# Optimization experiments

Measured on AMD Instinct MI355X. Metric: run time of the kernel, lower is better.

The kernel has to match this reference:

```python
import jax, jax.numpy as jnp
from jax import lax
import numpy as np

D_MODEL = 1024
BATCH = 16
SEQ = 4096
DEPTH = 2
DEC_BATCH = 32
DEC_SEQ = 64
PAST_LEN = 4096

CHUNK = 64
N_MIXERS = 2
N_POOL_LAYERS = (DEPTH + 1) // 2
N_GDN_LAYERS = DEPTH // 2
EPS = 1e-6

POOL_EXPAND = 2
POOL_WIDTH = POOL_EXPAND * D_MODEL
POOL_WINDOWS = (2, 4, 8, 16)
N_POOL_GROUPS = len(POOL_WINDOWS)
POOL_GROUP_DIM = POOL_WIDTH // N_POOL_GROUPS
POOL_BUF = max(POOL_WINDOWS) - 1

GDN_HEAD_DIM = 128
GDN_QK_HEADS = D_MODEL // GDN_HEAD_DIM
GDN_V_HEADS = 2 * GDN_QK_HEADS
GDN_KEY_DIM = GDN_QK_HEADS * GDN_HEAD_DIM
GDN_VALUE_DIM = GDN_V_HEADS * GDN_HEAD_DIM
GDN_CONV_DIM = 2 * GDN_KEY_DIM + GDN_VALUE_DIM
GDN_CONV_WIDTH = 4
GDN_IN_DIM = GDN_CONV_DIM + GDN_VALUE_DIM + 2 * GDN_V_HEADS


def _rmsnorm(x, gain):
    xf = x.astype(jnp.float32)
    r = lax.rsqrt(jnp.mean(xf * xf, axis=-1, keepdims=True) + EPS)
    return xf * r * gain.astype(jnp.float32)


def _l2norm(x):
    xf = x.astype(jnp.float32)
    return xf * lax.rsqrt(jnp.sum(xf * xf, axis=-1, keepdims=True) + EPS)


def _pool_mixer(h, buf, start, w_in, w_group, scale, w_out):
    bsz, seqlen, _ = h.shape
    proj = h @ w_in
    u, z = proj[..., :POOL_WIDTH], proj[..., POOL_WIDTH:]
    ext = jnp.concatenate([buf.astype(u.dtype), u], axis=1)
    cs = jnp.cumsum(ext.astype(jnp.float32), axis=1)
    cs = jnp.pad(cs, ((0, 0), (1, 0), (0, 0)))
    pos = (start + jnp.arange(seqlen)).astype(jnp.float32)
    p = POOL_BUF
    pooled = []
    for gi, w in enumerate(POOL_WINDOWS):
        lo, hi = gi * POOL_GROUP_DIM, (gi + 1) * POOL_GROUP_DIM
        wsum = cs[:, p + 1:p + 1 + seqlen, lo:hi] - cs[:, p + 1 - w:p + 1 - w + seqlen, lo:hi]
        cnt = jnp.minimum(pos + 1.0, float(w))
        pooled.append(wsum / cnt[None, :, None])
    pooled = jnp.concatenate(pooled, axis=-1)
    d = (pooled - u.astype(jnp.float32)).reshape(bsz, seqlen, N_POOL_GROUPS, POOL_GROUP_DIM)
    y = jnp.einsum('blgc,gcd->blgd', d, w_group.astype(jnp.float32)).reshape(bsz, seqlen, POOL_WIDTH)
    y = y * scale.astype(jnp.float32) * jax.nn.silu(z.astype(jnp.float32))
    out = y.astype(h.dtype) @ w_out
    return out, ext[:, -POOL_BUF:]


def _chunked_gated_delta(q, k, v, g, beta, s0):
    bsz, seqlen, nh, dk = q.shape
    dv = v.shape[-1]
    c = min(CHUNK, seqlen)
    n = seqlen // c
    f32 = jnp.float32

    def blk(t):
        return t.astype(f32).reshape(bsz, n, c, nh, t.shape[-1]).transpose(0, 3, 1, 2, 4)

    qb, kb_, vb = blk(q), blk(k), blk(v)
    gb = g.astype(f32).reshape(bsz, n, c, nh).transpose(0, 3, 1, 2)
    bb = beta.astype(f32).reshape(bsz, n, c, nh).transpose(0, 3, 1, 2)
    gc = jnp.cumsum(gb, axis=-1)
    idx = jnp.arange(c)
    incl = idx[:, None] >= idx[None, :]
    strict = idx[:, None] > idx[None, :]
    diff = gc[..., :, None] - gc[..., None, :]
    decay = jnp.where(incl, jnp.exp(jnp.where(incl, diff, 0.0)), 0.0)
    kbeta = kb_ * bb[..., None]
    lmat = jnp.where(strict, jnp.einsum('bhncd,bhnjd->bhncj', kbeta, kb_) * decay, 0.0)
    rhs = jnp.concatenate([vb * bb[..., None], kbeta * jnp.exp(gc)[..., None]], axis=-1)
    sol = lax.linalg.triangular_solve(lmat, rhs, left_side=True, lower=True, unit_diagonal=True)
    value, kcd = sol[..., :dv], sol[..., dv:]
    aqk = jnp.einsum('bhncd,bhnjd->bhncj', qb, kb_) * decay
    qdec = qb * jnp.exp(gc)[..., None]
    glast = gc[..., -1]
    kdec = kb_ * jnp.exp(glast[..., None] - gc)[..., None]
    xs = tuple(jnp.moveaxis(t, 2, 0) for t in (value, kcd, aqk, qdec, kdec, glast))

    def step(s, inp):
        val, kc, a, qd, kd, gl = inp
        v_new = val - jnp.einsum('bhcd,bhde->bhce', kc, s)
        o = jnp.einsum('bhcd,bhde->bhce', qd, s) + jnp.einsum('bhcj,bhje->bhce', a, v_new)
        s = s * jnp.exp(gl)[..., None, None] + jnp.einsum('bhcd,bhce->bhde', kd, v_new)
        return s, o

    s_fin, o = lax.scan(step, s0.astype(f32), xs)
    o = o.transpose(1, 0, 3, 2, 4).reshape(bsz, seqlen, nh, dv)
    return o, s_fin


def _gdn_mixer(h, conv_buf, s0, w_in, conv_w, a_log, dt_bias, norm_w, w_out):
    bsz, seqlen, _ = h.shape
    proj = h @ w_in
    o1 = GDN_CONV_DIM
    o2 = o1 + GDN_VALUE_DIM
    o3 = o2 + GDN_V_HEADS
    qkv, z, a, b = proj[..., :o1], proj[..., o1:o2], proj[..., o2:o3], proj[..., o3:]
    ext = jnp.concatenate([conv_buf.astype(qkv.dtype), qkv], axis=1)
    conv = ext[:, 0:seqlen] * conv_w[0]
    for t in range(1, GDN_CONV_WIDTH):
        conv = conv + ext[:, t:t + seqlen] * conv_w[t]
    conv = jax.nn.silu(conv)
    q = conv[..., :GDN_KEY_DIM].reshape(bsz, seqlen, GDN_QK_HEADS, GDN_HEAD_DIM)
    k = conv[..., GDN_KEY_DIM:2 * GDN_KEY_DIM].reshape(bsz, seqlen, GDN_QK_HEADS, GDN_HEAD_DIM)
    v = conv[..., 2 * GDN_KEY_DIM:].reshape(bsz, seqlen, GDN_V_HEADS, GDN_HEAD_DIM)
    rep = GDN_V_HEADS // GDN_QK_HEADS
    q = jnp.repeat(_l2norm(q) * GDN_HEAD_DIM ** -0.5, rep, axis=2)
    k = jnp.repeat(_l2norm(k), rep, axis=2)
    beta = jax.nn.sigmoid(b.astype(jnp.float32))
    g = -jnp.exp(a_log.astype(jnp.float32)) * jax.nn.softplus(a.astype(jnp.float32) + dt_bias.astype(jnp.float32))
    o, s_new = _chunked_gated_delta(q, k, v, g, beta, s0)
    zg = jax.nn.silu(z.astype(jnp.float32)).reshape(bsz, seqlen, GDN_V_HEADS, GDN_HEAD_DIM)
    o = _rmsnorm(o, norm_w) * zg
    out = o.reshape(bsz, seqlen, GDN_VALUE_DIM).astype(h.dtype) @ w_out
    return out, ext[:, -(GDN_CONV_WIDTH - 1):], s_new


def _trunk(x, c, pool_bufs, conv_bufs, rec_states, start,
           norm_gain, ada_w, ada_b, pool_w_in, pool_w_group, pool_scale, pool_w_out,
           gdn_w_in, gdn_conv_w, gdn_a_log, gdn_dt_bias, gdn_norm_w, gdn_w_out, final_gain):
    new_pool, new_conv, new_rec = [], [], []
    for i in range(DEPTH):
        mod = jax.nn.silu(c) @ ada_w[i] + ada_b[i]
        shift, scale, gate = jnp.split(mod, 3, axis=-1)
        h = (_rmsnorm(x, norm_gain[i]) * (1.0 + scale[:, None, :]) + shift[:, None, :]).astype(x.dtype)
        j = i // N_MIXERS
        if i % N_MIXERS == 0:
            out, buf = _pool_mixer(h, pool_bufs[j], start, pool_w_in[j], pool_w_group[j],
                                   pool_scale[j], pool_w_out[j])
            new_pool.append(buf)
        else:
            out, cbuf, s_new = _gdn_mixer(h, conv_bufs[j], rec_states[j], gdn_w_in[j], gdn_conv_w[j],
                                          gdn_a_log[j], gdn_dt_bias[j], gdn_norm_w[j], gdn_w_out[j])
            new_conv.append(cbuf)
            new_rec.append(s_new)
        x = x + gate[:, None, :] * out
    y = _rmsnorm(x, final_gain).astype(x.dtype)
    return y, jnp.stack(new_pool), jnp.stack(new_conv), jnp.stack(new_rec)


def setup_inputs(seed: int = 0) -> dict:
    key = jax.random.key(seed)
    ks = jax.random.split(key, 24)
    f32 = jnp.float32

    def nrm(k, shape, s):
        return jax.random.normal(k, shape, f32) * s

    dt = jnp.exp(jax.random.uniform(ks[17], (N_GDN_LAYERS, GDN_V_HEADS), f32, np.log(0.001), np.log(0.1)))
    return {
        'x_prompt': nrm(ks[0], (BATCH, SEQ, D_MODEL), 1.0),
        'x_sample': nrm(ks[1], (DEC_BATCH, DEC_SEQ, D_MODEL), 1.0),
        'c_prompt': nrm(ks[2], (BATCH, D_MODEL), 1.0),
        'c_sample': nrm(ks[3], (DEC_BATCH, D_MODEL), 1.0),
        'state_pool': nrm(ks[4], (N_POOL_LAYERS, DEC_BATCH, POOL_BUF, POOL_WIDTH), 1.0),
        'state_conv': nrm(ks[5], (N_GDN_LAYERS, DEC_BATCH, GDN_CONV_WIDTH - 1, GDN_CONV_DIM), 1.0),
        'state_rec': nrm(ks[6], (N_GDN_LAYERS, DEC_BATCH, GDN_V_HEADS, GDN_HEAD_DIM, GDN_HEAD_DIM), GDN_HEAD_DIM ** -0.5),
        'norm_gain': 1.0 + nrm(ks[7], (DEPTH, D_MODEL), 0.05),
        'ada_w': nrm(ks[8], (DEPTH, D_MODEL, 3 * D_MODEL), 0.5 * D_MODEL ** -0.5),
        'ada_b': nrm(ks[9], (DEPTH, 3 * D_MODEL), 0.02),
        'pool_w_in': nrm(ks[10], (N_POOL_LAYERS, D_MODEL, 2 * POOL_WIDTH), D_MODEL ** -0.5),
        'pool_w_group': nrm(ks[11], (N_POOL_LAYERS, N_POOL_GROUPS, POOL_GROUP_DIM, POOL_GROUP_DIM), POOL_GROUP_DIM ** -0.5),
        'pool_scale': 1.0 + nrm(ks[12], (N_POOL_LAYERS, POOL_WIDTH), 0.1),
        'pool_w_out': nrm(ks[13], (N_POOL_LAYERS, POOL_WIDTH, D_MODEL), POOL_WIDTH ** -0.5),
        'gdn_w_in': nrm(ks[14], (N_GDN_LAYERS, D_MODEL, GDN_IN_DIM), D_MODEL ** -0.5),
        'gdn_conv_w': nrm(ks[15], (N_GDN_LAYERS, GDN_CONV_WIDTH, GDN_CONV_DIM), 0.5),
        'gdn_a_log': jnp.log(jax.random.uniform(ks[16], (N_GDN_LAYERS, GDN_V_HEADS), f32, 1.0, 16.0)),
        'gdn_dt_bias': jnp.log(jnp.expm1(dt)),
        'gdn_norm_w': 1.0 + nrm(ks[18], (N_GDN_LAYERS, GDN_HEAD_DIM), 0.05),
        'gdn_w_out': nrm(ks[19], (N_GDN_LAYERS, GDN_VALUE_DIM, D_MODEL), GDN_VALUE_DIM ** -0.5),
        'final_gain': 1.0 + nrm(ks[20], (D_MODEL,), 0.05),
    }


def reference(x_prompt, x_sample, c_prompt, c_sample, state_pool, state_conv, state_rec,
              norm_gain, ada_w, ada_b, pool_w_in, pool_w_group, pool_scale, pool_w_out,
              gdn_w_in, gdn_conv_w, gdn_a_log, gdn_dt_bias, gdn_norm_w, gdn_w_out, final_gain):
    nb = x_prompt.shape[0]
    zero_pool = jnp.zeros((N_POOL_LAYERS, nb, POOL_BUF, POOL_WIDTH), x_prompt.dtype)
    zero_conv = jnp.zeros((N_GDN_LAYERS, nb, GDN_CONV_WIDTH - 1, GDN_CONV_DIM), x_prompt.dtype)
    zero_rec = jnp.zeros((N_GDN_LAYERS, nb, GDN_V_HEADS, GDN_HEAD_DIM, GDN_HEAD_DIM), jnp.float32)
    y_prompt, pool_p, conv_p, rec_p = _trunk(
        x_prompt, c_prompt, zero_pool, zero_conv, zero_rec, 0,
        norm_gain, ada_w, ada_b, pool_w_in, pool_w_group, pool_scale, pool_w_out,
        gdn_w_in, gdn_conv_w, gdn_a_log, gdn_dt_bias, gdn_norm_w, gdn_w_out, final_gain)
    y_sample, pool_s, conv_s, rec_s = _trunk(
        x_sample, c_sample, state_pool, state_conv, state_rec, PAST_LEN,
        norm_gain, ada_w, ada_b, pool_w_in, pool_w_group, pool_scale, pool_w_out,
        gdn_w_in, gdn_conv_w, gdn_a_log, gdn_dt_bias, gdn_norm_w, gdn_w_out, final_gain)
    return (y_prompt, y_sample, pool_p, conv_p, rec_p, pool_s, conv_s, rec_s)
```

## Files before the change

kernel.hip:

```cpp
#include <hip/hip_runtime.h>
#include <hip/hip_cooperative_groups.h>
#include <cstdio>
namespace cg = cooperative_groups;

#define LAS __attribute__((address_space(3)))
typedef unsigned short bf16_t;
typedef short bf16x8 __attribute__((ext_vector_type(8)));
typedef short bf16x4 __attribute__((ext_vector_type(4)));
typedef float f32x4 __attribute__((ext_vector_type(4)));
typedef unsigned u32x4 __attribute__((ext_vector_type(4)));
typedef unsigned u32x2 __attribute__((ext_vector_type(2)));

constexpr int DM = 1024, TP = 65536, TS = 2048, T = TP + TS, NSEQ = 48, NCHUNK = T / 64;
constexpr int NT = 512, LDS_BYTES = 147456;
constexpr float EPS = 1e-6f;

constexpr size_t SZ_BIG = (size_t)T * 2048 * 2;
constexpr size_t WS_W1T = 0;
constexpr size_t WS_WGT = WS_W1T + (size_t)4096 * 1024 * 2;
constexpr size_t WS_W2T = WS_WGT + (size_t)2048 * 512 * 2;
constexpr size_t WS_W3T = WS_W2T + (size_t)1024 * 2048 * 2;
constexpr size_t WS_W4T = WS_W3T + (size_t)6400 * 1024 * 2;
constexpr size_t WS_MOD = WS_W4T + (size_t)1024 * 2048 * 2;
constexpr size_t WS_AB = WS_MOD + (size_t)2 * 48 * 3072 * 4;
// ... 20 lines not shown
    const float* norm_gain; const float* ada_w; const float* ada_b;
    const float* pool_w_in; const float* pool_w_group; const float* pool_scale; const float* pool_w_out;
    const float* gdn_w_in; const float* gdn_conv_w; const float* gdn_a_log; const float* gdn_dt_bias; const float* gdn_norm_w; const float* gdn_w_out;
    const float* final_gain;
    float* out; unsigned char* ws;
};

__device__ __forceinline__ unsigned cvt_pk_bf16(float lo, float hi) { unsigned r; asm volatile("v_cvt_pk_bf16_f32 %0, %1, %2" : "=v"(r) : "v"(lo), "v"(hi)); return r; }
__device__ __forceinline__ float bf_lo(unsigned w) { return __uint_as_float(w << 16); }
__device__ __forceinline__ float bf_hi(unsigned w) { return __uint_as_float(w & 0xffff0000u); }
__device__ __forceinline__ float silu_f(float x) { return x * __builtin_amdgcn_rcpf(1.0f + __expf(-x)); }
__device__ __forceinline__ void unpack8(const u32x4 w, float (&f)[8]) { f[0] = bf_lo(w.x); f[1] = bf_hi(w.x); f[2] = bf_lo(w.y); f[3] = bf_hi(w.y); f[4] = bf_lo(w.z); f[5] = bf_hi(w.z); f[6] = bf_lo(w.w); f[7] = bf_hi(w.w); }
__device__ __forceinline__ u32x4 pack8(const float (&f)[8]) { u32x4 w; w.x = cvt_pk_bf16(f[0], f[1]); w.y = cvt_pk_bf16(f[2], f[3]); w.z = cvt_pk_bf16(f[4], f[5]); w.w = cvt_pk_bf16(f[6], f[7]); return w; }
__device__ __forceinline__ int seq_of_row(int row) { return row < TP ? (row >> 12) : 16 + ((row - TP) >> 6); }

namespace pg8 {
constexpr int BM = 256, BK = 64, HALF = 128, HTB = HALF * BK * 2, STAGE_BYTES = 8 * HTB, NXCD = 8, WGM = 8;
__device__ __forceinline__ int lds_byte(int r, int c) { const int st = (r >> 4) * 2 + (c >> 5), rr = r & 15, cc = c & 31, ob = rr * 64 + cc * 2; return st * 1024 + (ob ^ (((ob >> 9) & 1) << 5)); }
__device__ __forceinline__ void stage_rc(int b, int& R, int& C) { const int st = b / 1024, sb = b % 1024, swz = sb ^ (((sb >> 9) & 1) << 5); R = (st >> 1) * 16 + swz / 64; C = (st & 1) * 32 + (swz % 64) / 2; }
__device__ __forceinline__ int perm32(int rho) { const int n = rho >> 4, i = rho & 15; return 8 * (i >> 2) + 4 * n + (i & 3); }
struct Unit { int pm, pn; };
struct Gemm { const bf16_t* A; const bf16_t* Bt; int M, N, K, lda, ldb, a_grp_div; long a_gstride; };
struct StaticOrder {
    int nM, nN, nwg, G, c;
    __device__ void init(int M, int N, int G_, int c_) { nM = M / BM; nN = N / BM; nwg = nM * nN; G = G_; c = c_; }
    __device__ bool next(int i, Unit& u) const {
        const long L = (long)i * G + c; if (L >= nwg) return false;
        int wgid = (int)L; { const int q = nwg / NXCD, r = nwg % NXCD, xcd = wgid % NXCD, off = wgid / NXCD; wgid = (xcd < r ? xcd * (q + 1) : r * (q + 1) + (xcd - r) * q) + off; }
        const int nig = WGM * nN, gid = wgid / nig, fm = gid * WGM, gsz = (nM - fm) < WGM ? (nM - fm) : WGM;
        u.pm = fm + ((wgid % nig) % gsz); u.pn = (wgid % nig) / gsz; return true;
    }
};

template <class Epi>
__device__ __forceinline__ void gemm_phase(LAS unsigned char* lds, const Gemm g, const StaticOrder& S, const Epi& E) {
    const int tid = threadIdx.x, wid = __builtin_amdgcn_readfirstlane(tid >> 6), lane = tid & 63, wr = wid >> 2, wc = wid & 3, fr = lane & 15, fq = lane >> 4;
    const int K = g.K, nt = K / BK;
// ... 6 lines not shown
    const size_t tsA = 2 * hsA, tsB = 2 * hsB;
    const unsigned ldsw = (unsigned)wid * 1024u;
    const int aoff = lds_byte(wr * 64 + fr, fq * 8), boff = lds_byte(wc * 32 + fr, fq * 8);
#define PG8_SA(b, h) (((b) * 2 + (h)) * HTB)
#define PG8_SB(b, h) ((4 + (b) * 2 + (h)) * HTB)
#define PG8_STAGE(bufoff, gbase, voff) do { _Pragma("unroll") for (int _i = 0; _i < 2; ++_i) \
        __builtin_amdgcn_global_load_lds((const unsigned*)((const char*)(gbase) + (voff)[_i]), (LAS unsigned*)(lds + (bufoff) + ldsw + _i * 8192), 16, 0, 0); } while (0)
#define PG8_LDA(dst, b, h) do { _Pragma("unroll") for (int m = 0; m < 4; ++m) _Pragma("unroll") for (int k = 0; k < 2; ++k) dst[m][k] = *(const LAS bf16x8*)(lds + PG8_SA(b, h) + aoff + m * 2048 + k * 1024); } while (0)
#define PG8_LDB(dst, b, h) do { _Pragma("unroll") for (int n = 0; n < 2; ++n) _Pragma("unroll") for (int k = 0; k < 2; ++k) dst[n][k] = *(const LAS bf16x8*)(lds + PG8_SB(b, h) + boff + n * 2048 + k * 1024); } while (0)
#define PG8_MMA(ai, bj, At, Bt) do { __builtin_amdgcn_s_setprio(1); _Pragma("unroll") for (int m = 0; m < 4; ++m) _Pragma("unroll") for (int n = 0; n < 2; ++n) _Pragma("unroll") for (int k = 0; k < 2; ++k) \
        acc[ai][bj][m][n] = __builtin_amdgcn_mfma_f32_16x16x32_bf16(Bt[n][k], At[m][k], acc[ai][bj][m][n], 0, 0, 0); __builtin_amdgcn_s_setprio(0); } while (0)
#define PG8_WAIT_V(n) asm volatile("s_waitcnt vmcnt(" #n ")" ::: "memory")
#define PG8_WAIT_L(n) asm volatile("s_waitcnt lgkmcnt(" #n ")" ::: "memory")
#define PG8_BAR __builtin_amdgcn_s_barrier()
#define PG8_SCHED __builtin_amdgcn_sched_barrier(0)
#define PG8_APTR(u) ((const char*)g.A + (size_t)(u).pm * tsA + (g.a_grp_div ? (size_t)((u).pn / g.a_grp_div) * (size_t)g.a_gstride : (size_t)0))
#define PG8_BPTR(u) ((const char*)g.Bt + (size_t)(u).pn * tsB)
    Unit cur, nxt; int ui = 0;
    if (!S.next(0, cur)) return;
    f32x4 acc[2][2][4][2];
#pragma unroll
    for (int a = 0; a < 2; ++a)
#pragma unroll
        for (int b = 0; b < 2; ++b)
#pragma unroll
            for (int m = 0; m < 4; ++m)
#pragma unroll
                for (int n = 0; n < 2; ++n) acc[a][b][m][n] = (f32x4){0.f, 0.f, 0.f, 0.f};
    bf16x8 At[4][2], B0[2][2], B1[2][2];
    const char* cA = PG8_APTR(cur); const char* cB = PG8_BPTR(cur);
    PG8_STAGE(PG8_SB(0, 0), cB, voffB); PG8_STAGE(PG8_SA(0, 0), cA, voffA); PG8_STAGE(PG8_SB(0, 1), cB + hsB, voffB); PG8_STAGE(PG8_SA(0, 1), cA + hsA, voffA);
// ... 140 lines not shown
    bf16_t* QKV;
    __device__ __forceinline__ void operator()(const f32x4 (&acc)[2][2][4][2], const Unit& u, int wr, int wc, int fr, int fq) const {
        const int row0 = u.pm * BM + wr * 64 + fr; const int col0 = 2048 + u.pn * BM + wc * 32 + 8 * fq;
#pragma unroll
        for (int ai = 0; ai < 2; ++ai)
#pragma unroll
            for (int m = 0; m < 4; ++m) { bf16_t* rowp = QKV + (size_t)(row0 + ai * HALF + m * 16) * 4096 + col0;
#pragma unroll
                for (int bj = 0; bj < 2; ++bj) { const u32x4 o = *(const u32x4*)(rowp + bj * HALF); float of[8]; unpack8(o, of);
                    const f32x4 v0 = acc[ai][bj][m][0], v1 = acc[ai][bj][m][1];
                    u32x4 w; w.x = cvt_pk_bf16(of[0] * silu_f(v0[0]), of[1] * silu_f(v0[1])); w.y = cvt_pk_bf16(of[2] * silu_f(v0[2]), of[3] * silu_f(v0[3]));
                    w.z = cvt_pk_bf16(of[4] * silu_f(v1[0]), of[5] * silu_f(v1[1])); w.w = cvt_pk_bf16(of[6] * silu_f(v1[2]), of[7] * silu_f(v1[3]));
                    *(u32x4*)(rowp + bj * HALF) = w; } }
    }
};
}

__device__ void transpose_tile(const float* src, int ld_src, int k0, int ncol0, int ncols_valid, bf16_t* dst, int ld_dst, int dst_row0, float* tile) {
    const int tid = threadIdx.x;
    { const int r = tid >> 4, c4 = (tid & 15) * 4;
#pragma unroll
        for (int i = 0; i < 2; ++i) { const int row = r + 32 * i; f32x4 v = (f32x4){0.f, 0.f, 0.f, 0.f};
            if (ncol0 + c4 < ncols_valid) v = *(const f32x4*)(src + (size_t)(k0 + row) * ld_src + ncol0 + c4);
            tile[row * 65 + c4 + 0] = v[0]; tile[row * 65 + c4 + 1] = v[1]; tile[row * 65 + c4 + 2] = v[2]; tile[row * 65 + c4 + 3] = v[3]; } }
    __syncthreads();
    { const int n = tid >> 3, k8 = (tid & 7) * 8; float f[8];
#pragma unroll
        for (int j = 0; j < 8; ++j) f[j] = tile[(k8 + j) * 65 + n];
        *(u32x4*)(dst + (size_t)(dst_row0 + n) * ld_dst + k0 + k8) = pack8(f); }
    __syncthreads();
// ... 183 lines not shown
#pragma unroll
            for (int j = 0; j < 8; ++j) { h0[j] = sp[j]; h1[j] = sp[4096 + j]; h2[j] = sp[8192 + j]; } }
        else {
#pragma unroll
            for (int j = 0; j < 8; ++j) { h0[j] = 0.f; h1[j] = 0.f; h2[j] = 0.f; } }
        u32x4 xr[16];
#pragma unroll
        for (int i = 0; i < 16; ++i) xr[i] = *(const u32x4*)(QKV + (size_t)(t0 + r0 + i) * 4096 + ch);
        __syncthreads();
#pragma unroll
        for (int i = 0; i < 16; ++i) {
            bf16_t* rp = QKV + (size_t)(t0 + r0 + i) * 4096 + ch; float x[8], o[8]; unpack8(xr[i], x);
            float ss = 0.f;
#pragma unroll
            for (int j = 0; j < 8; ++j) { const float cv = wv[0][j] * h0[j] + wv[1][j] * h1[j] + wv[2][j] * h2[j] + wv[3][j] * x[j]; o[j] = silu_f(cv); ss += o[j] * o[j]; h0[j] = h1[j]; h1[j] = h2[j]; h2[j] = x[j]; }
            if (qt < 2) { ss += __shfl_xor(ss, 1); ss += __shfl_xor(ss, 2); ss += __shfl_xor(ss, 4); ss += __shfl_xor(ss, 8);
                const float sc = rsqrtf(ss + EPS) * (qt == 0 ? 0.08838834764831845f : 1.0f);
#pragma unroll
                for (int j = 0; j < 8; ++j) o[j] *= sc; }
            *(u32x4*)rp = pack8(o);
            if (si.last && stream == 3 && i >= 13) { float* op = p.out + (si.sample ? O_CONV_S + ((size_t)(si.sq - 16) * 3 + (i - 13)) * 4096 : O_CONV_P + ((size_t)si.sq * 3 + (i - 13)) * 4096) + ch;
                *(f32x4*)op = (f32x4){x[0], x[1], x[2], x[3]}; *(f32x4*)(op + 4) = (f32x4){x[4], x[5], x[6], x[7]}; }
        }
        if (qt == 0) {
#pragma unroll
            for (int hh = 0; hh < 2; ++hh) { const int h = wid * 2 + hh; const float a = AB[(size_t)(t0 + lane) * 32 + h], b = AB[(size_t)(t0 + lane) * 32 + 16 + h];
                const float xx = a + p.gdn_dt_bias[h]; const float sp = xx > 20.f ? xx : log1pf(expf(xx)); float g = -expf(p.gdn_a_log[h]) * sp;
#pragma unroll
                for (int o = 1; o < 64; o <<= 1) { const float t = __shfl_up(g, o); if (lane >= o) g += t; }
                GC[((size_t)chunk * 16 + h) * 64 + lane] = g; BETA[((size_t)chunk * 16 + h) * 64 + lane] = 1.0f / (1.0f + expf(-b)); }
        }
// ... 48 lines not shown
#pragma unroll
            for (int j4 = 0; j4 < i; j4 += 4) { const f32x4 l = *(const f32x4*)(Lw + i * 68 + j4);
                s0 -= l[0] * t[j4]; if (j4 + 1 < i) s1 -= l[1] * t[j4 + 1]; if (j4 + 2 < i) s2 -= l[2] * t[j4 + 2]; if (j4 + 3 < i) s3 -= l[3] * t[j4 + 3]; }
            t[i] = (s0 + s1) + (s2 + s3);
        }
        const float bc = btp[lane];
        bf16_t* ah = AH + (size_t)wi * 4096 + lane;
#pragma unroll
        for (int i = 0; i < 64; ++i) ah[i * 64] = (bf16_t)(cvt_pk_bf16(t[i] * bc, 0.f) & 0xffffu);
        __builtin_amdgcn_wave_barrier();
    }
}

__device__ __forceinline__ bf16x8 pack_acc2(const f32x4 a, const f32x4 b) { u32x4 w; w.x = cvt_pk_bf16(a[0], a[1]); w.y = cvt_pk_bf16(a[2], a[3]); w.z = cvt_pk_bf16(b[0], b[1]); w.w = cvt_pk_bf16(b[2], b[3]); return __builtin_bit_cast(bf16x8, w); }
__device__ __forceinline__ bf16x8 ld_perm(const bf16_t* ptr) { const u32x2 a = *(const u32x2*)ptr, b = *(const u32x2*)(ptr + 16); u32x4 w; w.x = a.x; w.y = a.y; w.z = b.x; w.w = b.y; return __builtin_bit_cast(bf16x8, w); }
__device__ void phase_j2(const Params& p, unsigned char* lds_g) {
    bf16_t* QKV = (bf16_t*)(p.ws + WS_R1); const float* GC = (const float*)(p.ws + WS_GC);
    const bf16_t* AH = (const bf16_t*)(p.out + O_Y); const bf16_t* AQK = AH + (size_t)NCHUNK * 16 * 4096;
    const int tid = threadIdx.x, lane = tid & 63, w = tid >> 6, c = lane & 15, q4 = lane >> 4;
    constexpr int KN_OFF = 0, QN_OFF = 17408, KT_OFF = 34816, VT_OFF = 53248, AH_OFF = 71680, AQ_OFF = 80896, OS_OFF = 90112, SSQ_OFF = 107520;
    LAS unsigned char* L = (LAS unsigned char*)lds_g;
    LAS bf16_t* KT = (LAS bf16_t*)(L + KT_OFF); LAS bf16_t* VT = (LAS bf16_t*)(L + VT_OFF); LAS bf16_t* OS = (LAS bf16_t*)(L + OS_OFF);
    LAS float* SSQ = (LAS float*)(L + SSQ_OFF);
    const float nw = p.gdn_norm_w[16 * w + c];
    const int rowl = tid & 63, seg = tid >> 6;
    int par = 0;
    u32x4 rk0, rk1, rq0, rq1, rv0, rv1, ra, rqk;
#define J2_LOAD(chunk_) do { const size_t t0_ = (size_t)(chunk_) * 64; const size_t ci_ = (size_t)(chunk_) * 16 + h; \
        const bf16_t* kb_ = QKV + (t0_ + rowl) * 4096 + 1024 + hk * 128 + seg * 16; const bf16_t* qb_ = QKV + (t0_ + rowl) * 4096 + hk * 128 + seg * 16; const bf16_t* vb_ = QKV + (t0_ + rowl) * 4096 + 2048 + h * 128 + seg * 16; \
        rk0 = *(const u32x4*)kb_; rk1 = *(const u32x4*)(kb_ + 8); rq0 = *(const u32x4*)qb_; rq1 = *(const u32x4*)(qb_ + 8); rv0 = *(const u32x4*)vb_; rv1 = *(const u32x4*)(vb_ + 8); \
        ra = *(const u32x4*)(AH + ci_ * 4096 + tid * 8); rqk = *(const u32x4*)(AQK + ci_ * 4096 + tid * 8); } while (0)
#define J2_STORE() do { *(LAS u32x4*)(L + KN_OFF + rowl * 272 + seg * 32) = rk0; *(LAS u32x4*)(L + KN_OFF + rowl * 272 + seg * 32 + 16) = rk1; \
        *(LAS u32x4*)(L + QN_OFF + rowl * 272 + seg * 32) = rq0; *(LAS u32x4*)(L + QN_OFF + rowl * 272 + seg * 32 + 16) = rq1; \
        { const unsigned kw_[8] = {rk0.x, rk0.y, rk0.z, rk0.w, rk1.x, rk1.y, rk1.z, rk1.w}; const unsigned vw_[8] = {rv0.x, rv0.y, rv0.z, rv0.w, rv1.x, rv1.y, rv1.z, rv1.w}; \
          _Pragma("unroll") for (int j_ = 0; j_ < 8; ++j_) { KT[(seg * 16 + 2 * j_) * 72 + rowl] = (bf16_t)(kw_[j_] & 0xffffu); KT[(seg * 16 + 2 * j_ + 1) * 72 + rowl] = (bf16_t)(kw_[j_] >> 16); \
              VT[(seg * 16 + 2 * j_) * 72 + rowl] = (bf16_t)(vw_[j_] & 0xffffu); VT[(seg * 16 + 2 * j_ + 1) * 72 + rowl] = (bf16_t)(vw_[j_] >> 16); } } \
        *(LAS u32x4*)(L + AH_OFF + (tid >> 3) * 144 + (tid & 7) * 16) = ra; *(LAS u32x4*)(L + AQ_OFF + (tid >> 3) * 144 + (tid & 7) * 16) = rqk; } while (0)
#define J2_FRAG(off_) ({ const u32x2 a_ = *(const LAS u32x2*)(L + (off_)); const u32x2 b_ = *(const LAS u32x2*)(L + (off_) + 32); u32x4 w_; w_.x = a_.x; w_.y = a_.y; w_.z = b_.x; w_.w = b_.y; __builtin_bit_cast(bf16x8, w_); })
    for (int item = blockIdx.x; item < 768; item += gridDim.x) {
        int chunk0, nch, h; const float* s0 = nullptr; float* sout;
        if (item < 256) { const int b = item >> 4; h = item & 15; chunk0 = b * 64; nch = 64; sout = p.out + O_REC_P + ((size_t)b * 16 + h) * 16384; }
        else { const int b = (item - 256) >> 4; h = item & 15; chunk0 = 1024 + b; nch = 1; s0 = p.state_rec + ((size_t)b * 16 + h) * 16384; sout = p.out + O_REC_S + ((size_t)b * 16 + h) * 16384; }
        const int hk = h >> 1;
        f32x4 S[8];
#pragma unroll
        for (int mt = 0; mt < 8; ++mt) {
            if (s0) {
#pragma unroll
                for (int e = 0; e < 4; ++e) S[mt][e] = s0[(size_t)(16 * mt + 4 * q4 + e) * 128 + 16 * w + c]; }
            else S[mt] = (f32x4){0.f, 0.f, 0.f, 0.f};
        }
        J2_LOAD(chunk0);
        __syncthreads();
        J2_STORE();
        __syncthreads();
        for (int n = 0; n < nch; ++n, par ^= 1) {
            const int chunk = chunk0 + n; const size_t t0 = (size_t)chunk * 64; const size_t ci = (size_t)chunk * 16 + h;
            if (n + 1 < nch) J2_LOAD(chunk + 1);
            LAS float* ssq = SSQ + par * 512;
            const float* gcp = GC + ci * 64; const float gl = gcp[63]; const float egl = __expf(gl);
            f32x4 egc[4], edl[4];
#pragma unroll
            for (int mt = 0; mt < 4; ++mt) { const f32x4 g4 = *(const f32x4*)(gcp + 16 * mt + 4 * q4);
#pragma unroll
                for (int e = 0; e < 4; ++e) { egc[mt][e] = __expf(g4[e]); edl[mt][e] = __expf(gl - g4[e]); } }
            bf16x8 Sb[4];
#pragma unroll
            for (int ks = 0; ks < 4; ++ks) Sb[ks] = pack_acc2(S[2 * ks], S[2 * ks + 1]);
            f32x4 P[4], QS[4];
#pragma unroll
            for (int mt = 0; mt < 4; ++mt) { P[mt] = (f32x4){0.f, 0.f, 0.f, 0.f}; QS[mt] = (f32x4){0.f, 0.f, 0.f, 0.f};
#pragma unroll
                for (int ks = 0; ks < 4; ++ks) { const int o_ = (16 * mt + c) * 272 + (32 * ks + 4 * q4) * 2;
                    P[mt] = __builtin_amdgcn_mfma_f32_16x16x32_bf16(J2_FRAG(KN_OFF + o_), Sb[ks], P[mt], 0, 0, 0);
                    QS[mt] = __builtin_amdgcn_mfma_f32_16x16x32_bf16(J2_FRAG(QN_OFF + o_), Sb[ks], QS[mt], 0, 0, 0); } }
            f32x4 R[4];
#pragma unroll
            for (int mt = 0; mt < 4; ++mt) { const u32x2 vv = *(const LAS u32x2*)(L + VT_OFF + (16 * w + c) * 144 + (16 * mt + 4 * q4) * 2);
                R[mt][0] = bf_lo(vv.x) - egc[mt][0] * P[mt][0]; R[mt][1] = bf_hi(vv.x) - egc[mt][1] * P[mt][1]; R[mt][2] = bf_lo(vv.y) - egc[mt][2] * P[mt][2]; R[mt][3] = bf_hi(vv.y) - egc[mt][3] * P[mt][3]; }
            bf16x8 Rb[2];
#pragma unroll
            for (int k2 = 0; k2 < 2; ++k2) Rb[k2] = pack_acc2(R[2 * k2], R[2 * k2 + 1]);
            f32x4 Vn[4];
#pragma unroll
            for (int mt = 0; mt < 4; ++mt) { Vn[mt] = (f32x4){0.f, 0.f, 0.f, 0.f};
#pragma unroll
                for (int k2 = 0; k2 < 2; ++k2) Vn[mt] = __builtin_amdgcn_mfma_f32_16x16x32_bf16(J2_FRAG(AH_OFF + (16 * mt + c) * 144 + (32 * k2 + 4 * q4) * 2), Rb[k2], Vn[mt], 0, 0, 0); }
            bf16x8 Vb[2], Vsb[2];
#pragma unroll
            for (int k2 = 0; k2 < 2; ++k2) { Vb[k2] = pack_acc2(Vn[2 * k2], Vn[2 * k2 + 1]); Vsb[k2] = pack_acc2(Vn[2 * k2] * edl[2 * k2], Vn[2 * k2 + 1] * edl[2 * k2 + 1]); }
            f32x4 O[4];
#pragma unroll
            for (int mt = 0; mt < 4; ++mt) { O[mt] = QS[mt] * egc[mt];
#pragma unroll
                for (int k2 = 0; k2 < 2; ++k2) O[mt] = __builtin_amdgcn_mfma_f32_16x16x32_bf16(J2_FRAG(AQ_OFF + (16 * mt + c) * 144 + (32 * k2 + 4 * q4) * 2), Vb[k2], O[mt], 0, 0, 0); }
#pragma unroll
            for (int mt = 0; mt < 4; ++mt) { f32x4 sq = O[mt] * O[mt];
#pragma unroll
                for (int o = 1; o < 16; o <<= 1) { sq[0] += __shfl_xor(sq[0], o); sq[1] += __shfl_xor(sq[1], o); sq[2] += __shfl_xor(sq[2], o); sq[3] += __shfl_xor(sq[3], o); }
                if (c == 0) *(LAS f32x4*)(ssq + w * 64 + 16 * mt + 4 * q4) = sq; }
#pragma unroll
            for (int mt = 0; mt < 8; ++mt) { S[mt] = S[mt] * egl;
#pragma unroll
                for (int k2 = 0; k2 < 2; ++k2) S[mt] = __builtin_amdgcn_mfma_f32_16x16x32_bf16(J2_FRAG(KT_OFF + (16 * mt + c) * 144 + (32 * k2 + 4 * q4) * 2), Vsb[k2], S[mt], 0, 0, 0); }
            __syncthreads();
#pragma unroll
            for (int mt = 0; mt < 4; ++mt) { f32x4 tot = (f32x4){0.f, 0.f, 0.f, 0.f};
#pragma unroll
                for (int ww = 0; ww < 8; ++ww) tot += *(const LAS f32x4*)(ssq + ww * 64 + 16 * mt + 4 * q4);
#pragma unroll
                for (int e = 0; e < 4; ++e) { const float r = rsqrtf(tot[e] * (1.0f / 128.0f) + EPS); OS[(16 * mt + 4 * q4 + e) * 136 + 16 * w + c] = (bf16_t)(cvt_pk_bf16(O[mt][e] * r * nw, 0.f) & 0xffffu); } }
            __syncthreads();
            { const int row = tid >> 3, s8 = tid & 7; const u32x4 o0 = *(const LAS u32x4*)(L + OS_OFF + row * 272 + s8 * 32), o1 = *(const LAS u32x4*)(L + OS_OFF + row * 272 + s8 * 32 + 16);
              bf16_t* op = QKV + (t0 + row) * 4096 + 2048 + h * 128 + s8 * 16; *(u32x4*)op = o0; *(u32x4*)(op + 8) = o1; }
            if (n + 1 < nch) J2_STORE();
            __syncthreads();
        }
#pragma unroll
        for (int mt = 0; mt < 8; ++mt)
#pragma unroll
            for (int e = 0; e < 4; ++e) sout[(size_t)(16 * mt + 4 * q4 + e) * 128 + 16 * w + c] = S[mt][e];
    }
#undef J2_LOAD
#undef J2_STORE
#undef J2_FRAG
}

constexpr int N_PHASES = 14;
#ifndef PH_MASK
#define PH_MASK 0x3fff
#endif
#define PH_ON(n) (((PH_MASK) >> (n)) & 1)
#ifndef REP_MASK
#define REP_MASK 0
#endif
#define REP_ON(n) (((REP_MASK) >> (n)) & 1)
// ... 14 lines not shown
    SEAM(1);
    if (PH_ON(2) && IN(2)) { { pg8::Gemm g{H, W1t, T, 4096, 1024, 1024, 1024, 0, 0}; pg8::StaticOrder S; S.init(T, 4096, G, bid); pg8::EpiL0In E{R1, R2}; pg8::gemm_phase(ldsl, g, S, E); } }
    SEAM(2);
    if (PH_ON(3) && IN(3)) { phase_pool(p); }
    SEAM(3);
    if (PH_ON(4) && IN(4)) { { pg8::Gemm g{R3, Wgt, T, 2048, 512, 2048, 512, 2, 1024}; pg8::StaticOrder S; S.init(T, 2048, G, bid); pg8::EpiGrp E{R1, R2, p.pool_scale}; pg8::gemm_phase(ldsl, g, S, E); } }
    SEAM(4);
    if (PH_ON(5) && IN(5)) { { pg8::Gemm g{R1, W2t, T, 1024, 2048, 2048, 2048, 0, 0}; pg8::StaticOrder S; S.init(T, 1024, G, bid); pg8::EpiRes E{p.x_prompt, p.x_sample, X1, mod + 2048}; pg8::gemm_phase(ldsl, g, S, E); } }
    SEAM(5);
    if (PH_ON(6) && IN(6)) { phase_norm_mod(X1, X1 + (size_t)TP * 1024, p.norm_gain + 1024, mod + 48 * 3072, H); }
    SEAM(6);
    if (PH_ON(7) && IN(7)) { { pg8::Gemm g{H, W3t, T, 4352, 1024, 1024, 1024, 0, 0}; pg8::StaticOrder S; S.init(T, 4352, G, bid); pg8::EpiL1In E{R1, (bf16_t*)(ws + WS_STASH), (float*)(ws + WS_AB)}; pg8::gemm_phase(ldsl, g, S, E); } }
    SEAM(7);
    if (PH_ON(8) && IN(8)) { phase_conv(p); }
    SEAM(8);
    if (PH_ON(9) && IN(9)) { for (int r_ = 0; r_ <= ((rep_mask >> 9) & 1); ++r_) { if (r_) grid.sync(); phase_j1(p, lds); } }
    SEAM(9);
    if (PH_ON(10) && IN(10)) { phase_j2(p, lds); }
    SEAM(10);
    if (PH_ON(11) && IN(11)) { { pg8::Gemm g{H, W3t + (size_t)4352 * 1024, T, 2048, 1024, 1024, 1024, 0, 0}; pg8::StaticOrder S; S.init(T, 2048, G, bid); pg8::EpiZ E{R1}; pg8::gemm_phase(ldsl, g, S, E); } }
    SEAM(11);
    if (PH_ON(12) && IN(12)) { { pg8::Gemm g{R1 + 2048, W4t, T, 1024, 2048, 4096, 2048, 0, 0}; pg8::StaticOrder S; S.init(T, 1024, G, bid); pg8::EpiRes E{X1, X1 + (size_t)TP * 1024, X1, mod + 48 * 3072 + 2048}; pg8::gemm_phase(ldsl, g, S, E); } }
    SEAM(12);
    if (PH_ON(13) && IN(13)) { phase_norm_final(X1, p.final_gain, p.out + O_Y); }
    SEAM(13);
#undef IN
#undef SEAM
}

#ifndef MK_ONE_LAUNCH
#define MK_ONE_LAUNCH 1
#endif
extern "C" void kernel_launch(void* const* d_in, const int* in_sizes, int n_in, void* d_out, int out_size, void* d_ws, size_t ws_size, hipStream_t stream) {
// ... 28 lines not shown
```

Baseline: 4.835 ms.

## Restructure gated-DeltaNet chunk loop with software-pipelined fragment loads and precomputed gate exps

The sequential DeltaNet chunk phase is reordered so K/Q/AH/AQ/KT fragments are loaded from LDS into registers ahead of the MFMAs that consume them, with sched barriers pinning the interleaving. Gate exponentials are computed once per chunk into LDS during the staging step, replacing per-thread global reads and exp calls. The cross-wave sum of squares now uses DPP reductions and LDS atomics into one buffer instead of eight per-wave slots, and GEMM grouping WGM changes from 8 to 4. This adds register pressure from the held fragments and relies on careful barrier and zeroing logic for the atomic accumulators.

```diff
diff --git a/kernel.hip b/kernel.hip
--- a/kernel.hip
+++ b/kernel.hip
@@ -58,13 +58,20 @@
 __device__ __forceinline__ u32x4 pack8(const float (&f)[8]) { u32x4 w; w.x = cvt_pk_bf16(f[0], f[1]); w.y = cvt_pk_bf16(f[2], f[3]); w.z = cvt_pk_bf16(f[4], f[5]); w.w = cvt_pk_bf16(f[6], f[7]); return w; }
 __device__ __forceinline__ int seq_of_row(int row) { return row < TP ? (row >> 12) : 16 + ((row - TP) >> 6); }
 
+__device__ __forceinline__ float dpp_sum16(float v) {
+    v += __int_as_float(__builtin_amdgcn_update_dpp(0, __float_as_int(v), 0xB1, 0xF, 0xF, true));
+    v += __int_as_float(__builtin_amdgcn_update_dpp(0, __float_as_int(v), 0x4E, 0xF, 0xF, true));
+    v += __int_as_float(__builtin_amdgcn_update_dpp(0, __float_as_int(v), 0x141, 0xF, 0xF, true));
+    v += __int_as_float(__builtin_amdgcn_update_dpp(0, __float_as_int(v), 0x140, 0xF, 0xF, true));
+    return v;
+}
 namespace pg8 {
-constexpr int BM = 256, BK = 64, HALF = 128, HTB = HALF * BK * 2, STAGE_BYTES = 8 * HTB, NXCD = 8, WGM = 8;
+constexpr int BM = 256, BK = 64, HALF = 128, HTB = HALF * BK * 2, STAGE_BYTES = 8 * HTB, NXCD = 8, WGM = 4;
 __device__ __forceinline__ int lds_byte(int r, int c) { const int st = (r >> 4) * 2 + (c >> 5), rr = r & 15, cc = c & 31, ob = rr * 64 + cc * 2; return st * 1024 + (ob ^ (((ob >> 9) & 1) << 5)); }
 __device__ __forceinline__ void stage_rc(int b, int& R, int& C) { const int st = b / 1024, sb = b % 1024, swz = sb ^ (((sb >> 9) & 1) << 5); R = (st >> 1) * 16 + swz / 64; C = (st & 1) * 32 + (swz % 64) / 2; }
 __device__ __forceinline__ int perm32(int rho) { const int n = rho >> 4, i = rho & 15; return 8 * (i >> 2) + 4 * n + (i & 3); }
 struct Unit { int pm, pn; };
-struct Gemm { const bf16_t* A; const bf16_t* Bt; int M, N, K, lda, ldb, a_grp_div; long a_gstride; };
+struct Gemm { const bf16_t* A; const bf16_t* Bt; int M, N, K, lda, ldb, a_grp_div; long a_gstride; int pm_mask = 0xffff; };
 struct StaticOrder {
     int nM, nN, nwg, G, c;
     __device__ void init(int M, int N, int G_, int c_) { nM = M / BM; nN = N / BM; nwg = nM * nN; G = G_; c = c_; }
@@ -101,7 +108,7 @@
 #define PG8_WAIT_L(n) asm volatile("s_waitcnt lgkmcnt(" #n ")" ::: "memory")
 #define PG8_BAR __builtin_amdgcn_s_barrier()
 #define PG8_SCHED __builtin_amdgcn_sched_barrier(0)
-#define PG8_APTR(u) ((const char*)g.A + (size_t)(u).pm * tsA + (g.a_grp_div ? (size_t)((u).pn / g.a_grp_div) * (size_t)g.a_gstride : (size_t)0))
+#define PG8_APTR(u) ((const char*)g.A + (size_t)((u).pm & g.pm_mask) * tsA + (g.a_grp_div ? (size_t)((u).pn / g.a_grp_div) * (size_t)g.a_gstride : (size_t)0))
 #define PG8_BPTR(u) ((const char*)g.Bt + (size_t)(u).pn * tsB)
     Unit cur, nxt; int ui = 0;
     if (!S.next(0, cur)) return;
@@ -272,6 +279,22 @@
                     *(u32x4*)(rowp + bj * HALF) = w; } }
     }
 };
+struct EpiNull {
+    static constexpr bool PERM = true;
+    float* sink;
+    __device__ __forceinline__ void operator()(const f32x4 (&acc)[2][2][4][2], const Unit& u, int wr, int wc, int fr, int fq) const {
+        float t = 0.f;
+#pragma unroll
+        for (int ai = 0; ai < 2; ++ai)
+#pragma unroll
+            for (int bj = 0; bj < 2; ++bj)
+#pragma unroll
+                for (int m = 0; m < 4; ++m)
+#pragma unroll
+                    for (int n = 0; n < 2; ++n) t += acc[ai][bj][m][n][0] + acc[ai][bj][m][n][1] + acc[ai][bj][m][n][2] + acc[ai][bj][m][n][3];
+        if (t == 12345.678f) sink[0] = t;
+    }
+};
 }
 
 __device__ void transpose_tile(const float* src, int ld_src, int k0, int ncol0, int ncols_valid, bf16_t* dst, int ld_dst, int dst_row0, float* tile) {
@@ -485,7 +508,7 @@
             float ss = 0.f;
 #pragma unroll
             for (int j = 0; j < 8; ++j) { const float cv = wv[0][j] * h0[j] + wv[1][j] * h1[j] + wv[2][j] * h2[j] + wv[3][j] * x[j]; o[j] = silu_f(cv); ss += o[j] * o[j]; h0[j] = h1[j]; h1[j] = h2[j]; h2[j] = x[j]; }
-            if (qt < 2) { ss += __shfl_xor(ss, 1); ss += __shfl_xor(ss, 2); ss += __shfl_xor(ss, 4); ss += __shfl_xor(ss, 8);
+            if (qt < 2) { ss = dpp_sum16(ss);
                 const float sc = rsqrtf(ss + EPS) * (qt == 0 ? 0.08838834764831845f : 1.0f);
 #pragma unroll
                 for (int j = 0; j < 8; ++j) o[j] *= sc; }
@@ -564,7 +587,8 @@
 
 __device__ __forceinline__ bf16x8 pack_acc2(const f32x4 a, const f32x4 b) { u32x4 w; w.x = cvt_pk_bf16(a[0], a[1]); w.y = cvt_pk_bf16(a[2], a[3]); w.z = cvt_pk_bf16(b[0], b[1]); w.w = cvt_pk_bf16(b[2], b[3]); return __builtin_bit_cast(bf16x8, w); }
 __device__ __forceinline__ bf16x8 ld_perm(const bf16_t* ptr) { const u32x2 a = *(const u32x2*)ptr, b = *(const u32x2*)(ptr + 16); u32x4 w; w.x = a.x; w.y = a.y; w.z = b.x; w.w = b.y; return __builtin_bit_cast(bf16x8, w); }
-__device__ void phase_j2(const Params& p, unsigned char* lds_g) {
+#define LDS_BARRIER() do { asm volatile("s_waitcnt lgkmcnt(0)" ::: "memory"); __builtin_amdgcn_s_barrier(); asm volatile("" ::: "memory"); } while (0)
+__device__ void phase_j2(const Params& p, unsigned char* lds_g, bool dry) {
     bf16_t* QKV = (bf16_t*)(p.ws + WS_R1); const float* GC = (const float*)(p.ws + WS_GC);
     const bf16_t* AH = (const bf16_t*)(p.out + O_Y); const bf16_t* AQK = AH + (size_t)NCHUNK * 16 * 4096;
     const int tid = threadIdx.x, lane = tid & 63, w = tid >> 6, c = lane & 15, q4 = lane >> 4;
@@ -575,17 +599,21 @@
     const float nw = p.gdn_norm_w[16 * w + c];
     const int rowl = tid & 63, seg = tid >> 6;
     int par = 0;
-    u32x4 rk0, rk1, rq0, rq1, rv0, rv1, ra, rqk;
+    if (tid < 128) ((LAS float*)(L + 111616 + 1024))[tid] = 0.f;
+    u32x4 rk0, rk1, rq0, rq1, rv0, rv1, ra, rqk; float ngate, ngl;
+    LAS float* GEX = (LAS float*)(L + 111616);
+    LAS float* SSQT = (LAS float*)(L + 111616 + 1024);
 #define J2_LOAD(chunk_) do { const size_t t0_ = (size_t)(chunk_) * 64; const size_t ci_ = (size_t)(chunk_) * 16 + h; \
         const bf16_t* kb_ = QKV + (t0_ + rowl) * 4096 + 1024 + hk * 128 + seg * 16; const bf16_t* qb_ = QKV + (t0_ + rowl) * 4096 + hk * 128 + seg * 16; const bf16_t* vb_ = QKV + (t0_ + rowl) * 4096 + 2048 + h * 128 + seg * 16; \
         rk0 = *(const u32x4*)kb_; rk1 = *(const u32x4*)(kb_ + 8); rq0 = *(const u32x4*)qb_; rq1 = *(const u32x4*)(qb_ + 8); rv0 = *(const u32x4*)vb_; rv1 = *(const u32x4*)(vb_ + 8); \
-        ra = *(const u32x4*)(AH + ci_ * 4096 + tid * 8); rqk = *(const u32x4*)(AQK + ci_ * 4096 + tid * 8); } while (0)
+        ra = *(const u32x4*)(AH + ci_ * 4096 + tid * 8); rqk = *(const u32x4*)(AQK + ci_ * 4096 + tid * 8); \
+        ngate = GC[ci_ * 64 + rowl]; ngl = GC[ci_ * 64 + 63]; } while (0)
 #define J2_STORE() do { *(LAS u32x4*)(L + KN_OFF + rowl * 272 + seg * 32) = rk0; *(LAS u32x4*)(L + KN_OFF + rowl * 272 + seg * 32 + 16) = rk1; \
         *(LAS u32x4*)(L + QN_OFF + rowl * 272 + seg * 32) = rq0; *(LAS u32x4*)(L + QN_OFF + rowl * 272 + seg * 32 + 16) = rq1; \
         { const unsigned kw_[8] = {rk0.x, rk0.y, rk0.z, rk0.w, rk1.x, rk1.y, rk1.z, rk1.w}; const unsigned vw_[8] = {rv0.x, rv0.y, rv0.z, rv0.w, rv1.x, rv1.y, rv1.z, rv1.w}; \
           _Pragma("unroll") for (int j_ = 0; j_ < 8; ++j_) { KT[(seg * 16 + 2 * j_) * 72 + rowl] = (bf16_t)(kw_[j_] & 0xffffu); KT[(seg * 16 + 2 * j_ + 1) * 72 + rowl] = (bf16_t)(kw_[j_] >> 16); \
               VT[(seg * 16 + 2 * j_) * 72 + rowl] = (bf16_t)(vw_[j_] & 0xffffu); VT[(seg * 16 + 2 * j_ + 1) * 72 + rowl] = (bf16_t)(vw_[j_] >> 16); } } \
-        *(LAS u32x4*)(L + AH_OFF + (tid >> 3) * 144 + (tid & 7) * 16) = ra; *(LAS u32x4*)(L + AQ_OFF + (tid >> 3) * 144 + (tid & 7) * 16) = rqk; } while (0)
+        *(LAS u32x4*)(L + AH_OFF + (tid >> 3) * 144 + (tid & 7) * 16) = ra; *(LAS u32x4*)(L + AQ_OFF + (tid >> 3) * 144 + (tid & 7) * 16) = rqk; if (tid < 64) { GEX[tid] = __expf(ngate); GEX[64 + tid] = __expf(ngl - ngate); if (tid == 63) GEX[128] = __expf(ngl); } } while (0)
 #define J2_FRAG(off_) ({ const u32x2 a_ = *(const LAS u32x2*)(L + (off_)); const u32x2 b_ = *(const LAS u32x2*)(L + (off_) + 32); u32x4 w_; w_.x = a_.x; w_.y = a_.y; w_.z = b_.x; w_.w = b_.y; __builtin_bit_cast(bf16x8, w_); })
     for (int item = blockIdx.x; item < 768; item += gridDim.x) {
         int chunk0, nch, h; const float* s0 = nullptr; float* sout;
@@ -593,83 +621,122 @@
         else { const int b = (item - 256) >> 4; h = item & 15; chunk0 = 1024 + b; nch = 1; s0 = p.state_rec + ((size_t)b * 16 + h) * 16384; sout = p.out + O_REC_S + ((size_t)b * 16 + h) * 16384; }
         const int hk = h >> 1;
         f32x4 S[8];
+        { int loff = (4 * q4) * 128 + 16 * w + c; asm volatile("" : "+v"(loff));
 #pragma unroll
         for (int mt = 0; mt < 8; ++mt) {
             if (s0) {
 #pragma unroll
-                for (int e = 0; e < 4; ++e) S[mt][e] = s0[(size_t)(16 * mt + 4 * q4 + e) * 128 + 16 * w + c]; }
+                for (int e = 0; e < 4; ++e) S[mt][e] = s0[loff + (16 * mt + e) * 128]; }
             else S[mt] = (f32x4){0.f, 0.f, 0.f, 0.f};
-        }
+        } }
         J2_LOAD(chunk0);
-        __syncthreads();
+        LDS_BARRIER();
         J2_STORE();
-        __syncthreads();
+        LDS_BARRIER();
         for (int n = 0; n < nch; ++n, par ^= 1) {
             const int chunk = chunk0 + n; const size_t t0 = (size_t)chunk * 64; const size_t ci = (size_t)chunk * 16 + h;
+            const float egl = GEX[128];
             if (n + 1 < nch) J2_LOAD(chunk + 1);
-            LAS float* ssq = SSQ + par * 512;
-            const float* gcp = GC + ci * 64; const float gl = gcp[63]; const float egl = __expf(gl);
-            f32x4 egc[4], edl[4];
-#pragma unroll
-            for (int mt = 0; mt < 4; ++mt) { const f32x4 g4 = *(const f32x4*)(gcp + 16 * mt + 4 * q4);
-#pragma unroll
-                for (int e = 0; e < 4; ++e) { egc[mt][e] = __expf(g4[e]); edl[mt][e] = __expf(gl - g4[e]); } }
+            LAS float* ssq = SSQT + par * 64;
             bf16x8 Sb[4];
 #pragma unroll
             for (int ks = 0; ks < 4; ++ks) Sb[ks] = pack_acc2(S[2 * ks], S[2 * ks + 1]);
+#define J2_SB() __builtin_amdgcn_sched_barrier(0)
+#define J2_LDKQ(dstk, dstq, mt_) do { _Pragma("unroll") for (int ks_ = 0; ks_ < 4; ++ks_) { const int o_ = (16 * (mt_) + c) * 272 + (32 * ks_ + 4 * q4) * 2; dstk[ks_] = J2_FRAG(KN_OFF + o_); dstq[ks_] = J2_FRAG(QN_OFF + o_); } } while (0)
+#define J2_MMKQ(srck, srcq, mt_) do { _Pragma("unroll") for (int ks_ = 0; ks_ < 4; ++ks_) { P[mt_] = __builtin_amdgcn_mfma_f32_16x16x32_bf16(srck[ks_], Sb[ks_], P[mt_], 0, 0, 0); QS[mt_] = __builtin_amdgcn_mfma_f32_16x16x32_bf16(srcq[ks_], Sb[ks_], QS[mt_], 0, 0, 0); } } while (0)
             f32x4 P[4], QS[4];
 #pragma unroll
-            for (int mt = 0; mt < 4; ++mt) { P[mt] = (f32x4){0.f, 0.f, 0.f, 0.f}; QS[mt] = (f32x4){0.f, 0.f, 0.f, 0.f};
-#pragma unroll
-                for (int ks = 0; ks < 4; ++ks) { const int o_ = (16 * mt + c) * 272 + (32 * ks + 4 * q4) * 2;
-                    P[mt] = __builtin_amdgcn_mfma_f32_16x16x32_bf16(J2_FRAG(KN_OFF + o_), Sb[ks], P[mt], 0, 0, 0);
-                    QS[mt] = __builtin_amdgcn_mfma_f32_16x16x32_bf16(J2_FRAG(QN_OFF + o_), Sb[ks], QS[mt], 0, 0, 0); } }
+            for (int mt = 0; mt < 4; ++mt) { P[mt] = (f32x4){0.f, 0.f, 0.f, 0.f}; QS[mt] = (f32x4){0.f, 0.f, 0.f, 0.f}; }
+            bf16x8 ka[4], qa[4], kb2[4], qb2[4]; u32x2 vv[4];
+            J2_LDKQ(ka, qa, 0); J2_LDKQ(kb2, qb2, 1);
+            J2_SB(); J2_MMKQ(ka, qa, 0); J2_LDKQ(ka, qa, 2);
+            J2_SB(); J2_MMKQ(kb2, qb2, 1); J2_LDKQ(kb2, qb2, 3);
+            J2_SB(); J2_MMKQ(ka, qa, 2);
+            bf16x8 ahf[4][2], aqf[4][2];
+#pragma unroll
+            for (int mt = 0; mt < 4; ++mt)
+#pragma unroll
+                for (int k2 = 0; k2 < 2; ++k2) ahf[mt][k2] = J2_FRAG(AH_OFF + (16 * mt + c) * 144 + (32 * k2 + 4 * q4) * 2);
+            f32x4 egc[4];
+#pragma unroll
+            for (int mt = 0; mt < 4; ++mt) { egc[mt] = *(const LAS f32x4*)(GEX + 16 * mt + 4 * q4);
+                vv[mt] = *(const LAS u32x2*)(L + VT_OFF + (16 * w + c) * 144 + (16 * mt + 4 * q4) * 2); }
+            J2_SB(); J2_MMKQ(kb2, qb2, 3);
+            J2_SB();
+            f32x4 edl[4];
+#pragma unroll
+            for (int mt = 0; mt < 4; ++mt) edl[mt] = *(const LAS f32x4*)(GEX + 64 + 16 * mt + 4 * q4);
             f32x4 R[4];
 #pragma unroll
-            for (int mt = 0; mt < 4; ++mt) { const u32x2 vv = *(const LAS u32x2*)(L + VT_OFF + (16 * w + c) * 144 + (16 * mt + 4 * q4) * 2);
-                R[mt][0] = bf_lo(vv.x) - egc[mt][0] * P[mt][0]; R[mt][1] = bf_hi(vv.x) - egc[mt][1] * P[mt][1]; R[mt][2] = bf_lo(vv.y) - egc[mt][2] * P[mt][2]; R[mt][3] = bf_hi(vv.y) - egc[mt][3] * P[mt][3]; }
+            for (int mt = 0; mt < 4; ++mt) { R[mt][0] = bf_lo(vv[mt].x) - egc[mt][0] * P[mt][0]; R[mt][1] = bf_hi(vv[mt].x) - egc[mt][1] * P[mt][1]; R[mt][2] = bf_lo(vv[mt].y) - egc[mt][2] * P[mt][2]; R[mt][3] = bf_hi(vv[mt].y) - egc[mt][3] * P[mt][3]; }
             bf16x8 Rb[2];
 #pragma unroll
             for (int k2 = 0; k2 < 2; ++k2) Rb[k2] = pack_acc2(R[2 * k2], R[2 * k2 + 1]);
+            J2_SB();
             f32x4 Vn[4];
 #pragma unroll
             for (int mt = 0; mt < 4; ++mt) { Vn[mt] = (f32x4){0.f, 0.f, 0.f, 0.f};
 #pragma unroll
-                for (int k2 = 0; k2 < 2; ++k2) Vn[mt] = __builtin_amdgcn_mfma_f32_16x16x32_bf16(J2_FRAG(AH_OFF + (16 * mt + c) * 144 + (32 * k2 + 4 * q4) * 2), Rb[k2], Vn[mt], 0, 0, 0); }
+                for (int k2 = 0; k2 < 2; ++k2) Vn[mt] = __builtin_amdgcn_mfma_f32_16x16x32_bf16(ahf[mt][k2], Rb[k2], Vn[mt], 0, 0, 0); }
+            J2_SB();
+#pragma unroll
+            for (int mt = 0; mt < 4; ++mt)
+#pragma unroll
+                for (int k2 = 0; k2 < 2; ++k2) aqf[mt][k2] = J2_FRAG(AQ_OFF + (16 * mt + c) * 144 + (32 * k2 + 4 * q4) * 2);
+            bf16x8 ktf[4][2];
+#pragma unroll
+            for (int mt = 0; mt < 4; ++mt)
+#pragma unroll
+                for (int k2 = 0; k2 < 2; ++k2) ktf[mt][k2] = J2_FRAG(KT_OFF + (16 * mt + c) * 144 + (32 * k2 + 4 * q4) * 2);
             bf16x8 Vb[2], Vsb[2];
 #pragma unroll
             for (int k2 = 0; k2 < 2; ++k2) { Vb[k2] = pack_acc2(Vn[2 * k2], Vn[2 * k2 + 1]); Vsb[k2] = pack_acc2(Vn[2 * k2] * edl[2 * k2], Vn[2 * k2 + 1] * edl[2 * k2 + 1]); }
+            J2_SB();
             f32x4 O[4];
 #pragma unroll
             for (int mt = 0; mt < 4; ++mt) { O[mt] = QS[mt] * egc[mt];
 #pragma unroll
-                for (int k2 = 0; k2 < 2; ++k2) O[mt] = __builtin_amdgcn_mfma_f32_16x16x32_bf16(J2_FRAG(AQ_OFF + (16 * mt + c) * 144 + (32 * k2 + 4 * q4) * 2), Vb[k2], O[mt], 0, 0, 0); }
-#pragma unroll
-            for (int mt = 0; mt < 4; ++mt) { f32x4 sq = O[mt] * O[mt];
-#pragma unroll
-                for (int o = 1; o < 16; o <<= 1) { sq[0] += __shfl_xor(sq[0], o); sq[1] += __shfl_xor(sq[1], o); sq[2] += __shfl_xor(sq[2], o); sq[3] += __shfl_xor(sq[3], o); }
-                if (c == 0) *(LAS f32x4*)(ssq + w * 64 + 16 * mt + 4 * q4) = sq; }
-#pragma unroll
-            for (int mt = 0; mt < 8; ++mt) { S[mt] = S[mt] * egl;
-#pragma unroll
-                for (int k2 = 0; k2 < 2; ++k2) S[mt] = __builtin_amdgcn_mfma_f32_16x16x32_bf16(J2_FRAG(KT_OFF + (16 * mt + c) * 144 + (32 * k2 + 4 * q4) * 2), Vsb[k2], S[mt], 0, 0, 0); }
-            __syncthreads();
-#pragma unroll
-            for (int mt = 0; mt < 4; ++mt) { f32x4 tot = (f32x4){0.f, 0.f, 0.f, 0.f};
-#pragma unroll
-                for (int ww = 0; ww < 8; ++ww) tot += *(const LAS f32x4*)(ssq + ww * 64 + 16 * mt + 4 * q4);
+                for (int k2 = 0; k2 < 2; ++k2) O[mt] = __builtin_amdgcn_mfma_f32_16x16x32_bf16(aqf[mt][k2], Vb[k2], O[mt], 0, 0, 0); }
+            J2_SB();
+#pragma unroll
+            for (int mt = 0; mt < 4; ++mt) { S[mt] = S[mt] * egl;
+#pragma unroll
+                for (int k2 = 0; k2 < 2; ++k2) S[mt] = __builtin_amdgcn_mfma_f32_16x16x32_bf16(ktf[mt][k2], Vsb[k2], S[mt], 0, 0, 0); }
+            J2_SB();
+#pragma unroll
+            for (int mt = 0; mt < 4; ++mt)
+#pragma unroll
+                for (int k2 = 0; k2 < 2; ++k2) ktf[mt][k2] = J2_FRAG(KT_OFF + (16 * (mt + 4) + c) * 144 + (32 * k2 + 4 * q4) * 2);
+#pragma unroll
+            for (int mt = 0; mt < 4; ++mt) { f32x4 sq = O[mt] * O[mt]; sq[0] = dpp_sum16(sq[0]); sq[1] = dpp_sum16(sq[1]); sq[2] = dpp_sum16(sq[2]); sq[3] = dpp_sum16(sq[3]);
+                if (c == 0) {
+#pragma unroll
+                    for (int e = 0; e < 4; ++e) __hip_atomic_fetch_add(ssq + 16 * mt + 4 * q4 + e, sq[e], __ATOMIC_RELAXED, __HIP_MEMORY_SCOPE_WORKGROUP); } }
+            J2_SB();
+#pragma unroll
+            for (int mt = 0; mt < 4; ++mt) { S[mt + 4] = S[mt + 4] * egl;
+#pragma unroll
+                for (int k2 = 0; k2 < 2; ++k2) S[mt + 4] = __builtin_amdgcn_mfma_f32_16x16x32_bf16(ktf[mt][k2], Vsb[k2], S[mt + 4], 0, 0, 0); }
+#undef J2_SB
+#undef J2_LDKQ
+#undef J2_MMKQ
+            LDS_BARRIER();
+#pragma unroll
+            for (int mt = 0; mt < 4; ++mt) { const f32x4 tot = *(const LAS f32x4*)(ssq + 16 * mt + 4 * q4);
 #pragma unroll
                 for (int e = 0; e < 4; ++e) { const float r = rsqrtf(tot[e] * (1.0f / 128.0f) + EPS); OS[(16 * mt + 4 * q4 + e) * 136 + 16 * w + c] = (bf16_t)(cvt_pk_bf16(O[mt][e] * r * nw, 0.f) & 0xffffu); } }
-            __syncthreads();
+            LDS_BARRIER();
             { const int row = tid >> 3, s8 = tid & 7; const u32x4 o0 = *(const LAS u32x4*)(L + OS_OFF + row * 272 + s8 * 32), o1 = *(const LAS u32x4*)(L + OS_OFF + row * 272 + s8 * 32 + 16);
-              bf16_t* op = QKV + (t0 + row) * 4096 + 2048 + h * 128 + s8 * 16; *(u32x4*)op = o0; *(u32x4*)(op + 8) = o1; }
+              bf16_t* op = QKV + (t0 + row) * 4096 + 2048 + h * 128 + s8 * 16; if (!dry) { *(u32x4*)op = o0; *(u32x4*)(op + 8) = o1; } }
             if (n + 1 < nch) J2_STORE();
-            __syncthreads();
-        }
+            if (tid < 64) SSQT[(par ^ 1) * 64 + tid] = 0.f;
+            LDS_BARRIER();
+        }
+        { int loff = (4 * q4) * 128 + 16 * w + c; asm volatile("" : "+v"(loff));
 #pragma unroll
         for (int mt = 0; mt < 8; ++mt)
 #pragma unroll
-            for (int e = 0; e < 4; ++e) sout[(size_t)(16 * mt + 4 * q4 + e) * 128 + 16 * w + c] = S[mt][e];
+            for (int e = 0; e < 4; ++e) if (!dry) sout[loff + (16 * mt + e) * 128] = S[mt][e]; }
     }
 #undef J2_LOAD
 #undef J2_STORE
@@ -714,9 +781,9 @@
     SEAM(7);
     if (PH_ON(8) && IN(8)) { phase_conv(p); }
     SEAM(8);
-    if (PH_ON(9) && IN(9)) { for (int r_ = 0; r_ <= ((rep_mask >> 9) & 1); ++r_) { if (r_) grid.sync(); phase_j1(p, lds); } }
+    if (PH_ON(9) && IN(9)) { phase_j1(p, lds); }
     SEAM(9);
-    if (PH_ON(10) && IN(10)) { phase_j2(p, lds); }
+    if (PH_ON(10) && IN(10)) { phase_j2(p, lds, false); }
     SEAM(10);
     if (PH_ON(11) && IN(11)) { { pg8::Gemm g{H, W3t + (size_t)4352 * 1024, T, 2048, 1024, 1024, 1024, 0, 0}; pg8::StaticOrder S; S.init(T, 2048, G, bid); pg8::EpiZ E{R1}; pg8::gemm_phase(ldsl, g, S, E); } }
     SEAM(11);
```

Result: faster. 4.733 ms (-2.1%).
